# Performance work log

Hardware: AMD Instinct MI355X
Metric: run time of the kernel (lower is better)

## Reference

```python
import math
import jax
import jax.numpy as jnp
from jax import lax

D_MODEL = 1024
BATCH = 8
SEQ = 4096
DEPTH = 4

CTX_LEN = 256
GRID_W = 64
N_MIXERS = 3
N_ATTN = (DEPTH + 2) // N_MIXERS
N_FNET = (DEPTH + 1) // N_MIXERS
N_RWKV = DEPTH // N_MIXERS
NORM_EPS = 1e-6

DA_HEADS = 8
DA_HEAD_DIM = D_MODEL // DA_HEADS // 2
Q_BLOCK = 128
ROPE_BASE = 10000.0
SUBLN_EPS = 1e-5

FN_GROUPS = 8
FN_GROUP_DIM = D_MODEL // FN_GROUPS

RW_HEAD_DIM = 64
RW_HEADS = D_MODEL // RW_HEAD_DIM
RW_DECAY_RANK = 64
RW_ICLR_RANK = 64
RW_GN_EPS = 64e-5


def rms_norm(x, gain, eps=NORM_EPS):
    xf = x.astype(jnp.float32)
    y = xf * lax.rsqrt(jnp.mean(xf * xf, axis=-1, keepdims=True) + eps)
    return (y * gain.astype(jnp.float32)).astype(x.dtype)


def ada_modulation(cond, w, b):
    m = jax.nn.silu(cond) @ w + b
    return jnp.split(m, 3, axis=-1)


def axial_rope_tables(n):
    rows = n // GRID_W
    row = jnp.repeat(jnp.arange(rows), GRID_W).astype(jnp.float32)
    col = jnp.tile(jnp.arange(GRID_W), rows).astype(jnp.float32)
    axis_dim = DA_HEAD_DIM // 2
    inv_freq = ROPE_BASE ** (-jnp.arange(0, axis_dim, 2, dtype=jnp.float32) / axis_dim)
    ang = jnp.stack([row[:, None] * inv_freq, col[:, None] * inv_freq], axis=1)
    return jnp.cos(ang), jnp.sin(ang)


def apply_axial_rope(t, cos, sin):
    quarter = DA_HEAD_DIM // 4
    tf = t.astype(jnp.float32).reshape(t.shape[:-1] + (2, 2, quarter))
    t1, t2 = tf[..., 0, :], tf[..., 1, :]
    c = cos[:, None, None]
    s = sin[:, None, None]
    out = jnp.stack([t1 * c - t2 * s, t2 * c + t1 * s], axis=-2)
    return out.reshape(t.shape).astype(t.dtype)


def diff_attend(q, k, v, lam):
    s = jnp.einsum('bqhzd,bkhzd->bhzqk', q, k).astype(jnp.float32)
    p = jax.nn.softmax(s, axis=-1)
    a = p[:, :, 0] - lam * p[:, :, 1]
    return jnp.einsum('bhqk,bkhe->bqhe', a.astype(v.dtype), v)


def diff_attention(h_lat, h_ctx, cos, sin, w_in, lam_q, lam_k, subln_gain, w_out, lambda_init, need_ctx_out):
    B, N, D = h_lat.shape
    H, d = DA_HEADS, DA_HEAD_DIM
    scale = d ** -0.5

    def project(h):
        L = h.shape[1]
        q, k, v, z = jnp.split(h @ w_in, 4, axis=-1)
        return (q.reshape(B, L, H, 2, d) * scale, k.reshape(B, L, H, 2, d),
                v.reshape(B, L, H, 2 * d), z)

    q_l, k_l, v_l, z_l = project(h_lat)
    q_c, k_c, v_c, z_c = project(h_ctx)
    q_l = apply_axial_rope(q_l, cos, sin)
    k_l = apply_axial_rope(k_l, cos, sin)
    lq = lam_q.astype(jnp.float32)
    lk = lam_k.astype(jnp.float32)
    lam = jnp.exp(jnp.sum(lq[0] * lk[0])) - jnp.exp(jnp.sum(lq[1] * lk[1])) + lambda_init

    def finish(o, z):
        L = o.shape[1]
        of = o.astype(jnp.float32)
        of = of * lax.rsqrt(jnp.mean(of * of, axis=-1, keepdims=True) + SUBLN_EPS)
        of = of * subln_gain.astype(jnp.float32) * (1.0 - lambda_init)
        return (of.reshape(B, L, D).astype(z.dtype) * jax.nn.silu(z)) @ w_out

    k_all = jnp.concatenate([k_c, k_l], axis=1)
    v_all = jnp.concatenate([v_c, v_l], axis=1)
    n_blocks = N // Q_BLOCK
    q_blocks = q_l.reshape(B, n_blocks, Q_BLOCK, H, 2, d).swapaxes(0, 1)
    o_l = lax.map(lambda qb: diff_attend(qb, k_all, v_all, lam), q_blocks)
    o_l = o_l.swapaxes(0, 1).reshape(B, N, H, 2 * d)
    y_l = finish(o_l, z_l)
    y_c = finish(diff_attend(q_c, k_c, v_c, lam), z_c) if need_ctx_out else None
    return y_l, y_c


def fourier_mix(h, w_in, w_group, w_out):
    B, L, D = h.shape
    u, z = jnp.split(h @ w_in, 2, axis=-1)
    ug = u.astype(jnp.float32).reshape(B, L, FN_GROUPS, FN_GROUP_DIM)
    f = jnp.fft.fftn(ug, axes=(1, 3), norm='ortho').real.astype(h.dtype)
    y = jnp.einsum('blgc,gce->blge', f, w_group).reshape(B, L, D)
    return (y * jax.nn.silu(z)) @ w_out


def centred_shift(s):
    sp = jnp.pad(s, ((0, 0), (1, 1), (0, 0)))
    return 0.5 * (sp[:, :-2] + sp[:, 2:])


def rwkv7_features(h, w_in, mu, w0, w_up, a0, a_up, k_k, k_a):
    B, L, D = h.shape
    p = h @ w_in
    s, z = p[..., :-D], p[..., -D:]
    s = s + mu * (centred_shift(s) - s)
    r, k, v = s[..., :D], s[..., D:2 * D], s[..., 2 * D:3 * D]
    wd = s[..., 3 * D:3 * D + 2 * RW_DECAY_RANK].reshape(B, L, 2, RW_DECAY_RANK)
    ad = s[..., 3 * D + 2 * RW_DECAY_RANK:].reshape(B, L, 2, RW_ICLR_RANK)
    w_pre = (w0 + jnp.einsum('blzr,zrd->blzd', jnp.tanh(wd), w_up)).astype(jnp.float32)
    decay = jnp.exp(-jnp.exp(-jax.nn.softplus(-w_pre) - 0.5))
    a = jax.nn.sigmoid((a0 + jnp.einsum('blzr,zrd->blzd', ad, a_up)).astype(jnp.float32))
    kk = (k * k_k).astype(jnp.float32).reshape(B, L, RW_HEADS, RW_HEAD_DIM)
    kk = (kk * lax.rsqrt(jnp.sum(kk * kk, axis=-1, keepdims=True) + 1e-12)).reshape(B, L, D)
    k_dir = k.astype(jnp.float32)[:, :, None] * (1.0 + (a - 1.0) * k_a.astype(jnp.float32))
    b = kk[:, :, None] * a
    return r.astype(jnp.float32), v.astype(jnp.float32), z, decay, kk, k_dir, b


def to_scan_layout(t):
    B, L = t.shape[:2]
    t = jnp.stack([t[:, :, 0], jnp.flip(t[:, :, 1], axis=1)], axis=0)
    return t.transpose(2, 0, 1, 3).reshape(L, 2, B, RW_HEADS, RW_HEAD_DIM)


def wkv7_step(S, inp):
    r, w, k, v, a, b = inp
    sa = jnp.einsum('zbhij,zbhj->zbhi', S, a)
    S = S * w[..., None, :] + sa[..., :, None] * b[..., None, :] + v[..., :, None] * k[..., None, :]
    return S, jnp.einsum('zbhij,zbhj->zbhi', S, r)


def wkv7_bidirectional(S0, r, decay, k_dir, v, kk, b):
    both = lambda t: jnp.stack([t, t], axis=2)
    seqs = (to_scan_layout(both(r)), to_scan_layout(decay), to_scan_layout(k_dir),
            to_scan_layout(both(v)), to_scan_layout(both(-kk)), to_scan_layout(b))
    S, y = lax.scan(wkv7_step, S0, seqs)
    y = y[:, 0] + jnp.flip(y[:, 1], axis=0)
    return S, y.transpose(1, 0, 2, 3)


def rwkv7_output(y, r, k_dir, v, z, r_k, ln_w, ln_b, w_out):
    B, L = y.shape[:2]
    yc = y - jnp.mean(y, axis=-1, keepdims=True)
    yn = yc * lax.rsqrt(jnp.mean(yc * yc, axis=-1, keepdims=True) + RW_GN_EPS)
    yn = yn.reshape(B, L, D_MODEL) * ln_w.astype(jnp.float32) + ln_b.astype(jnp.float32)
    heads = lambda t: t.reshape(B, L, RW_HEADS, RW_HEAD_DIM)
    bonus = jnp.sum(heads(r * jnp.mean(k_dir, axis=2) * r_k.astype(jnp.float32)), axis=-1, keepdims=True) * heads(v)
    o = (yn + bonus.reshape(B, L, D_MODEL)).astype(z.dtype) * jax.nn.silu(z)
    return o @ w_out


def rwkv7_mix(h_lat, h_ctx, w_in, mu, w0, w_up, a0, a_up, k_k, k_a, r_k, ln_w, ln_b, w_out, need_ctx_out):
    B = h_lat.shape[0]
    r_c, v_c, z_c, dec_c, kk_c, kd_c, b_c = rwkv7_features(h_ctx, w_in, mu, w0, w_up, a0, a_up, k_k, k_a)
    r_l, v_l, z_l, dec_l, kk_l, kd_l, b_l = rwkv7_features(h_lat, w_in, mu, w0, w_up, a0, a_up, k_k, k_a)
    S0 = jnp.zeros((2, B, RW_HEADS, RW_HEAD_DIM, RW_HEAD_DIM), jnp.float32)
    S_c, y_c = wkv7_bidirectional(S0, r_c, dec_c, kd_c, v_c, kk_c, b_c)
    _, y_l = wkv7_bidirectional(S_c, r_l, dec_l, kd_l, v_l, kk_l, b_l)
    out_l = rwkv7_output(y_l, r_l, kd_l, v_l, z_l, r_k, ln_w, ln_b, w_out)
    out_c = rwkv7_output(y_c, r_c, kd_c, v_c, z_c, r_k, ln_w, ln_b, w_out) if need_ctx_out else None
    return out_l, out_c


def setup_inputs(seed: int = 0) -> dict:
    key = jax.random.key(seed)
    ks = iter(jax.random.split(key, 32))
    D = D_MODEL
    R_ALL = 2 * RW_DECAY_RANK + 2 * RW_ICLR_RANK

    def nrm(shape, scale):
        return jax.random.normal(next(ks), shape, jnp.float32) * scale

    inputs = {}
    inputs['x'] = nrm((BATCH, SEQ, D), 1.0)
    inputs['c'] = nrm((BATCH, D), 1.0)
    inputs['ctx'] = nrm((BATCH, CTX_LEN, D), 1.0)
    inputs['c_ctx'] = nrm((D,), 1.0)
    inputs['norm_gain'] = 1.0 + nrm((DEPTH, D), 0.02)
    inputs['ada_w'] = nrm((DEPTH, D, 3 * D), 0.3 * D ** -0.5)
    inputs['ada_b'] = nrm((DEPTH, 3 * D), 0.02)
    inputs['final_gain'] = 1.0 + nrm((D,), 0.02)
    inputs['da_w_in'] = nrm((N_ATTN, D, 4 * D), D ** -0.5)
    inputs['da_lam_q'] = nrm((N_ATTN, 2, DA_HEAD_DIM), 0.1)
    inputs['da_lam_k'] = nrm((N_ATTN, 2, DA_HEAD_DIM), 0.1)
    inputs['da_subln_gain'] = 1.0 + nrm((N_ATTN, 2 * DA_HEAD_DIM), 0.02)
    inputs['da_w_out'] = nrm((N_ATTN, D, D), D ** -0.5)
    inputs['fn_w_in'] = nrm((N_FNET, D, 2 * D), D ** -0.5)
    inputs['fn_w_group'] = nrm((N_FNET, FN_GROUPS, FN_GROUP_DIM, FN_GROUP_DIM), FN_GROUP_DIM ** -0.5)
    inputs['fn_w_out'] = nrm((N_FNET, D, D), D ** -0.5)
    inputs['rw_w_in'] = nrm((N_RWKV, D, 4 * D + R_ALL), D ** -0.5)
    inputs['rw_mu'] = jax.random.uniform(next(ks), (N_RWKV, 3 * D + R_ALL), jnp.float32, 0.0, 1.0)
    inputs['rw_w0'] = jax.random.uniform(next(ks), (N_RWKV, 2, D), jnp.float32, -6.5, -1.5)
    inputs['rw_w_up'] = nrm((N_RWKV, 2, RW_DECAY_RANK, D), 0.1)
    inputs['rw_a0'] = nrm((N_RWKV, 2, D), 0.1)
    inputs['rw_a_up'] = nrm((N_RWKV, 2, RW_ICLR_RANK, D), RW_ICLR_RANK ** -0.5)
    inputs['rw_k_k'] = 0.85 + nrm((N_RWKV, D), 0.02)
    inputs['rw_k_a'] = 1.0 + nrm((N_RWKV, D), 0.02)
    inputs['rw_r_k'] = nrm((N_RWKV, D), 0.1)
    inputs['rw_ln_w'] = 1.0 + nrm((N_RWKV, D), 0.02)
    inputs['rw_ln_b'] = nrm((N_RWKV, D), 0.02)
    inputs['rw_w_out'] = nrm((N_RWKV, D, D), D ** -0.5)
    return inputs


def reference(x, c, ctx, c_ctx, norm_gain, ada_w, ada_b, final_gain,
              da_w_in, da_lam_q, da_lam_k, da_subln_gain, da_w_out,
              fn_w_in, fn_w_group, fn_w_out,
              rw_w_in, rw_mu, rw_w0, rw_w_up, rw_a0, rw_a_up, rw_k_k, rw_k_a, rw_r_k,
              rw_ln_w, rw_ln_b, rw_w_out):
    cos, sin = axial_rope_tables(x.shape[1])
    x_lat, x_ctx = x, ctx
    for i in range(DEPTH):
        last = i == DEPTH - 1
        kind = i % N_MIXERS
        j = i // N_MIXERS
        sh, sc, gt = ada_modulation(c, ada_w[i], ada_b[i])
        sh_c, sc_c, gt_c = ada_modulation(c_ctx, ada_w[i], ada_b[i])
        h_lat = rms_norm(x_lat, norm_gain[i]) * (1.0 + sc[:, None, :]) + sh[:, None, :]
        h_ctx = rms_norm(x_ctx, norm_gain[i]) * (1.0 + sc_c) + sh_c
        if kind == 0:
            lambda_init = 0.8 - 0.6 * math.exp(-0.3 * i)
            y_lat, y_ctx = diff_attention(h_lat, h_ctx, cos, sin, da_w_in[j], da_lam_q[j], da_lam_k[j],
                                          da_subln_gain[j], da_w_out[j], lambda_init, not last)
        elif kind == 1:
            y_lat = fourier_mix(h_lat, fn_w_in[j], fn_w_group[j], fn_w_out[j])
            y_ctx = None if last else fourier_mix(h_ctx, fn_w_in[j], fn_w_group[j], fn_w_out[j])
# ... rest of the reference not shown
```

## Files before the change

kernel.hip:

```cpp
#include <hip/hip_runtime.h>
#include <hip/hip_cooperative_groups.h>
#include <cstdio>
#include <cstdint>
#include <cmath>
namespace cg = cooperative_groups;

constexpr int TL = 32768, TCX = 2048, TT = TL + TCX, DM = 1024;
constexpr float QK_C2 = 0.125f * 1.4426950408889634f;
typedef float f32x2_t __attribute__((ext_vector_type(2)));
typedef __bf16 bf16x2_t __attribute__((ext_vector_type(2)));
__device__ __forceinline__ unsigned pkbf(float lo, float hi) { f32x2_t v = {lo, hi}; bf16x2_t b = __builtin_convertvector(v, bf16x2_t); return __builtin_bit_cast(unsigned, b); }
__device__ __forceinline__ float bflo(unsigned u) { return __uint_as_float(u << 16); }
__device__ __forceinline__ float bfhi(unsigned u) { return __uint_as_float(u & 0xffff0000u); }
__device__ __forceinline__ float bf1(unsigned short u) { return __uint_as_float(((unsigned)u) << 16); }
__device__ __forceinline__ float silu_f(float z) { return z * __builtin_amdgcn_rcpf(1.f + __expf(-z)); }
__device__ __forceinline__ int opaque_tid() { int t = threadIdx.x; asm volatile("" : "+v"(t)); return t; }
namespace pg8 {
#define PG8_LAS __attribute__((address_space(3)))
typedef unsigned short bf16_t;
typedef short bf16x8 __attribute__((ext_vector_type(8)));
typedef float f32x4 __attribute__((ext_vector_type(4)));
typedef unsigned u32x4 __attribute__((ext_vector_type(4)));
constexpr int BM = 256, BK = 64, HALF = 128, HTB = HALF * BK * 2  , STAGE_BYTES = 8 * HTB, NXCD = 8, WGM = 8;

// ... 115 lines not shown
    const bf16_t* Z; bf16_t* OG; int rowbase; int L;
    __device__ __forceinline__ void operator()(const f32x4 (&acc)[2][2][4][2], const Unit& u, int wr, int wc, int fr, int fq) const {
        const int k0 = u.pm * BM + wr * 64 + fr; const int b = u.pn >> 2; const int n0 = (u.pn & 3) * 256 + wc * 32 + 8 * fq;
#pragma unroll
        for (int ai = 0; ai < 2; ++ai)
#pragma unroll
            for (int m = 0; m < 4; ++m) { const size_t R = (size_t)(rowbase + b * L + k0 + ai * HALF + m * 16);
#pragma unroll
                for (int bj = 0; bj < 2; ++bj) { const size_t off = R * 1024 + n0 + bj * HALF;
                    const u32x4 zz = *(const u32x4*)(Z + off);
                    const f32x4 v0 = acc[ai][bj][m][0], v1 = acc[ai][bj][m][1];
                    u32x4 w;
                    w.x = pkbf(v0[0] * silu_f(bflo(zz.x)), v0[1] * silu_f(bfhi(zz.x))); w.y = pkbf(v0[2] * silu_f(bflo(zz.y)), v0[3] * silu_f(bfhi(zz.y)));
                    w.z = pkbf(v1[0] * silu_f(bflo(zz.z)), v1[1] * silu_f(bfhi(zz.z))); w.w = pkbf(v1[2] * silu_f(bflo(zz.w)), v1[3] * silu_f(bfhi(zz.w)));
                    *(u32x4*)(OG + off) = w; } }
    }
};
template <class Epi, class Sched, bool ALIGN_EPI = false, bool SP2 = false>
__device__ __forceinline__ void gemm_phase(PG8_LAS unsigned char* lds, const Gemm g, const Sched& S, const Epi& E) {
    const int tid = opaque_tid(), wid = __builtin_amdgcn_readfirstlane(tid >> 6), lane = tid & 63, wr = wid >> 2, wc = wid & 3, fr = lane & 15, fq = lane >> 4;
    const int K = g.K, nt = K / BK;
    unsigned voffA[2], voffB[2];
#pragma unroll
    for (int i = 0; i < 2; ++i) { int R, C; stage_rc(tid * 16 + i * 8192, R, C); const int Rb = Epi::PERM ? ((R & ~31) + perm32(R & 31)) : R;
        voffA[i] = (unsigned)(R * K + C) * 2u; voffB[i] = (unsigned)(Rb * K + C) * 2u; }
    const size_t kstep = (size_t)(BK * 2);
    const size_t hstep = (size_t)HALF * K * 2;
    const size_t tstep = 2 * hstep;
    const unsigned ldsw = (unsigned)wid * 1024u;
    const int aoff = lds_byte(wr * 64 + fr, fq * 8), boff = lds_byte(wc * 32 + fr, fq * 8);
// ... 99 lines not shown
#undef PG8_MMA
#undef PG8_WAIT_V
#undef PG8_WAIT_L
#undef PG8_BAR
#undef PG8_SCHED
}
}
#define LAS __attribute__((address_space(3)))
namespace att {
using bf16x8 = __attribute__((ext_vector_type(8))) short;
using s16x4 = __attribute__((ext_vector_type(4))) short;
using f32x16 = __attribute__((ext_vector_type(16))) float;
using u32x4 = __attribute__((ext_vector_type(4))) unsigned;
typedef unsigned short bf16_t;
__device__ __forceinline__ int crow(int r, int hi) { return (r & 3) + 8 * (r >> 2) + 4 * hi; }
constexpr int KSLOT = 8192, VSLOT = 16384, LDS_K = 0, LDS_V = 2 * KSLOT, LDS_WS = LDS_V + 3 * VSLOT, LDS_O1 = LDS_WS + 2048;
struct Args { const bf16_t* Q; const bf16_t* K; const bf16_t* V; const bf16_t* Z; bf16_t* O; const float* gain; float lam; float oml; int n_units; };

__device__ __forceinline__ void qkt(f32x16& p0, f32x16& p1, const LAS char* Kslot, const bf16x8* qr, const f32x16& negm, int r32, int hi) {
    const LAS char* kb = Kslot + hi * 1024 + r32 * 16;
    bf16x8 kf[8];
#pragma unroll
    for (int d0 = 0; d0 < 4; ++d0) { kf[2 * d0] = *(const LAS bf16x8*)(kb + d0 * 2048); kf[2 * d0 + 1] = *(const LAS bf16x8*)(kb + d0 * 2048 + 512); }
    asm volatile("s_waitcnt lgkmcnt(0)" ::: "memory"); __builtin_amdgcn_sched_barrier(0);
    p0 = __builtin_amdgcn_mfma_f32_32x32x16_bf16(kf[0], qr[0], negm, 0, 0, 0); p1 = __builtin_amdgcn_mfma_f32_32x32x16_bf16(kf[1], qr[0], negm, 0, 0, 0);
#pragma unroll
    for (int d0 = 1; d0 < 4; ++d0) { p0 = __builtin_amdgcn_mfma_f32_32x32x16_bf16(kf[2 * d0], qr[d0], p0, 0, 0, 0); p1 = __builtin_amdgcn_mfma_f32_32x32x16_bf16(kf[2 * d0 + 1], qr[d0], p1, 0, 0, 0); }
}
__device__ __forceinline__ float rowmax(const f32x16& p0, const f32x16& p1) {
    float a = fmaxf(p0[0], p1[0]);
#pragma unroll
    for (int r = 1; r < 16; ++r) a = fmaxf(a, fmaxf(p0[r], p1[r]));
    auto rr = __builtin_amdgcn_permlane32_swap(__float_as_uint(a), __float_as_uint(a), false, false);
    return fmaxf(__uint_as_float(rr[0]), __uint_as_float(rr[1]));
}
#define ATT_VRD(buf, d0) do { _Pragma("unroll") for (int ks = 0; ks < 4; ++ks) { \
        asm volatile("ds_read_b64_tr_b16 %0,%1 offset:%c2" : "=&v"(lo[buf][ks]) : "v"(vb), "i"((d0) * 4096 + ks * 1024) : "memory"); \
        asm volatile("ds_read_b64_tr_b16 %0,%1 offset:%c2" : "=&v"(hi[buf][ks]) : "v"(vb), "i"((d0) * 4096 + ks * 1024 + 512) : "memory"); } } while (0)
#define ATT_PK(b, k) (bf16x8){lo[b][k][0], lo[b][k][1], lo[b][k][2], lo[b][k][3], hi[b][k][0], hi[b][k][1], hi[b][k][2], hi[b][k][3]}
#define ATT_MM2(da, db) do { \
// ... 23 lines not shown
    const bf16_t* Qw = A.Q + (size_t)(qrow0 + wid * 32 + r32) * 1024 + h * 128 + z * 64;
    bf16x8 qr[4];
#pragma unroll
    for (int d0 = 0; d0 < 4; ++d0) qr[d0] = *(const bf16x8*)(Qw + d0 * 16 + hi * 8);
    const bf16_t* Kh = A.K + h * 128 + z * 64 + wid * 8 + (size_t)lane * 1024;
    const int pc0 = wid, pc1 = wid + 8;
    const bf16_t* Vh0 = A.V + h * 128 + (pc0 >> 2) * 32 + (lane & 3) * 8 + (size_t)(16 * (pc0 & 3) + (lane >> 2)) * 1024;
    const bf16_t* Vh1 = A.V + h * 128 + (pc1 >> 2) * 32 + (lane & 3) * 8 + (size_t)(16 * (pc1 & 3) + (lane >> 2)) * 1024;
    const int ctxrow = TL + b * 256, latrow = b * 4096;
#define ATT_TROW(t) ((isctx || (t) < 4) ? (ctxrow + 64 * (t)) : (latrow + 64 * ((t) - 4)))
#define ATT_DMA(t, slot, vslot) do { const size_t ro_ = (size_t)ATT_TROW(t) * 1024; \
        __builtin_amdgcn_global_load_lds((const unsigned*)(Kh + ro_), (LAS unsigned*)(shm + LDS_K + (slot) * KSLOT + wid * 1024), 16, 0, 0); \
        __builtin_amdgcn_global_load_lds((const unsigned*)(Vh0 + ro_), (LAS unsigned*)(shm + LDS_V + (vslot) * VSLOT + pc0 * 1024), 16, 0, 0); \
        __builtin_amdgcn_global_load_lds((const unsigned*)(Vh1 + ro_), (LAS unsigned*)(shm + LDS_V + (vslot) * VSLOT + pc1 * 1024), 16, 0, 0); } while (0)
    float mhat = 0.f, l_reg = 0.f;
    f32x16 negm = f32x16{};
#pragma unroll
    for (int d = 0; d < 4; ++d) o[d] = f32x16{};
    const bool pathB = wid >= 4;
    u32x4 pw0 = {0u, 0u, 0u, 0u}, pw1 = pw0, pw2 = pw0, pw3 = pw0;
    int vs_cur = 0, vs_prev = 2;
    ATT_DMA(0, 0, 0);
#pragma unroll 1
    for (int t = 0; t <= NT; ++t) {
        asm volatile("s_waitcnt vmcnt(0) lgkmcnt(0)\n\ts_barrier" ::: "memory");
        const int vs_next = (vs_cur == 2) ? 0 : vs_cur + 1;
        if (t + 1 < NT) ATT_DMA(t + 1, (t + 1) & 1, vs_next);
        if (pathB && t > 0) pv(o, vb0 + vs_prev * VSLOT, __builtin_bit_cast(bf16x8, pw0), __builtin_bit_cast(bf16x8, pw1), __builtin_bit_cast(bf16x8, pw2), __builtin_bit_cast(bf16x8, pw3));
        if (t < NT) {
            f32x16 p0, p1;
            qkt(p0, p1, shm + LDS_K + (t & 1) * KSLOT, qr, negm, r32, hi);
            const float rm = rowmax(p0, p1);
            if (t == 0 || __any(rm > 8.f)) {
                const float dl = (t == 0) ? rm : fmaxf(rm, 0.f); mhat += dl;
#pragma unroll
                for (int r = 0; r < 16; ++r) { p0[r] -= dl; p1[r] -= dl; negm[r] = -mhat; }
                if (t > 0) {
                    const float f = __builtin_amdgcn_exp2f(-dl); l_reg *= f;
                    if (hi == 0) wsf[r32] = f;
                    asm volatile("s_waitcnt lgkmcnt(0)" ::: "memory");
#pragma unroll
                    for (int r = 0; r < 16; ++r) { const float fr_ = wsf[crow(r, hi)];
#pragma unroll
                        for (int d = 0; d < 4; ++d) o[d][r] *= fr_; }
                    asm volatile("s_waitcnt lgkmcnt(0)" ::: "memory");
                }
            }
            f32x2_t sacc = {0.f, 0.f};
#pragma unroll
            for (int r = 0; r < 16; r += 2) { p0[r] = __builtin_amdgcn_exp2f(p0[r]); p0[r + 1] = __builtin_amdgcn_exp2f(p0[r + 1]); p1[r] = __builtin_amdgcn_exp2f(p1[r]); p1[r + 1] = __builtin_amdgcn_exp2f(p1[r + 1]);
                sacc += (f32x2_t){p0[r], p0[r + 1]}; sacc += (f32x2_t){p1[r], p1[r + 1]}; }
            l_reg += sacc.x + sacc.y;
            pw0 = (u32x4){pkbf(p0[0], p0[1]), pkbf(p0[2], p0[3]), pkbf(p0[4], p0[5]), pkbf(p0[6], p0[7])};
            pw1 = (u32x4){pkbf(p0[8], p0[9]), pkbf(p0[10], p0[11]), pkbf(p0[12], p0[13]), pkbf(p0[14], p0[15])};
            pw2 = (u32x4){pkbf(p1[0], p1[1]), pkbf(p1[2], p1[3]), pkbf(p1[4], p1[5]), pkbf(p1[6], p1[7])};
            pw3 = (u32x4){pkbf(p1[8], p1[9]), pkbf(p1[10], p1[11]), pkbf(p1[12], p1[13]), pkbf(p1[14], p1[15])};
            __builtin_amdgcn_sched_barrier(0);
            if (!pathB) pv(o, vb0 + vs_cur * VSLOT, __builtin_bit_cast(bf16x8, pw0), __builtin_bit_cast(bf16x8, pw1), __builtin_bit_cast(bf16x8, pw2), __builtin_bit_cast(bf16x8, pw3));
        }
        vs_prev = vs_cur; vs_cur = vs_next;
    }
    asm volatile("s_waitcnt lgkmcnt(0)\n\ts_barrier" ::: "memory");
#undef ATT_DMA
#undef ATT_TROW
    { auto rr = __builtin_amdgcn_permlane32_swap(__float_as_uint(l_reg), __float_as_uint(l_reg), false, false); l_reg = __uint_as_float(rr[0]) + __uint_as_float(rr[1]); }
    asm volatile("s_waitcnt lgkmcnt(0)" ::: "memory");
    if (hi == 0) wsf[32 + r32] = l_reg;
    asm volatile("s_waitcnt lgkmcnt(0)" ::: "memory");
#pragma unroll
    for (int r = 0; r < 16; ++r) { const float rl = 1.0f / wsf[32 + crow(r, hi)];
#pragma unroll
        for (int d = 0; d < 4; ++d) o[d][r] *= rl; }
    asm volatile("s_waitcnt lgkmcnt(0)" ::: "memory");
}
__device__ __forceinline__ void attn_unit(const Args& A, int b, int h, int qb, bool isctx, LAS char* shm) {
// ... 39 lines not shown
        const bool isctx = u >= 1024; const int bh = isctx ? (u - 1024) : (u >> 4); const int qb = isctx ? 0 : (u & 15);
        attn_unit(A, bh >> 3, bh & 7, qb, isctx, shm);
        asm volatile("s_waitcnt vmcnt(0) lgkmcnt(0)\n\ts_barrier" ::: "memory");
    }
}
}
typedef unsigned short bf16_t;
typedef float f32x4 __attribute__((ext_vector_type(4)));
typedef unsigned u32x4 __attribute__((ext_vector_type(4)));
typedef unsigned u32x2 __attribute__((ext_vector_type(2)));
constexpr size_t MiB = 1u << 20;
constexpr size_t WS_CTL = 0, WS_MOD = 1 * MiB, WS_ROPE = 1 * MiB + 512 * 1024, WS_BZ = 2 * MiB;
constexpr size_t WS_WDAIN = 9 * MiB, WS_WDAOUT = 25 * MiB, WS_WFNT = 29 * MiB, WS_WFNZ = 33 * MiB, WS_WFNOUT = 35 * MiB, WS_WRWIN = 37 * MiB, WS_WRWOUT = 46 * MiB;
constexpr size_t WS_XC = 48 * MiB, WS_HB = 56 * MiB, WS_BIG = 124 * MiB;
constexpr size_t WS_Q = WS_BIG, WS_K = WS_BIG + 68 * MiB, WS_V = WS_BIG + 136 * MiB, WS_Z = WS_BIG + 204 * MiB;
constexpr size_t WS_ATL = WS_BIG, WS_ATC = WS_BIG + 128 * MiB, WS_ZB = WS_BIG + 136 * MiB, WS_DFTL = 396 * MiB, WS_DFTC = 460 * MiB;
constexpr size_t WS_P = WS_BIG, WS_Y1 = 413 * MiB, WS_END = 482 * MiB;
constexpr int RWN = 4352;
constexpr int LDS_BYTES = 147456;

struct Params { const float* in[28]; float* out; unsigned char* ws; };

__device__ __forceinline__ float wave_sum(float v) {
#pragma unroll
    for (int o = 1; o < 64; o <<= 1) v += __shfl_xor(v, o);
    return v;
}
__device__ __forceinline__ void tr_item(const float* W, int ldw, int N, bf16_t* WT, int ldt, LAS float* scr, int item, int lane) {
    const int nblk = N / 32, kb = item / nblk, nb = item % nblk, k0 = 64 * kb, n0 = 32 * nb;
#pragma unroll 8
    for (int i = 0; i < 32; ++i) { const int kk = 2 * i + (lane >> 5); scr[kk * 33 + (lane & 31)] = W[(size_t)(k0 + kk) * ldw + n0 + (lane & 31)]; }
// ... 49 lines not shown
            for (int i = 0; i < 16; ++i) acc[i] = 0.f;
            for (int c = 0; c < 128; ++c) { const float a = win[kin * 129 + c];
#pragma unroll
                for (int i = 0; i < 16; ++i) acc[i] += a * Wcs[c * 128 + eg * 16 + i]; }
            bf16_t* WT = (bf16_t*)(ws + WS_WFNT);
#pragma unroll
            for (int i = 0; i < 16; ++i) WT[(size_t)(cs * 1024 + g * 128 + eg * 16 + i) * 1024 + kq * 64 + kin] = (bf16_t)(pkbf(acc[i], 0.f) & 0xffffu);
        }
        __syncthreads();
    }
    {
        LAS float* tc = (LAS float*)lds; LAS float* ts = (LAS float*)(lds + 16384);
        for (int j = tid; j < 4096; j += 512) { float s, c; sincospif((float)j / 2048.f, &s, &c); tc[j] = c; ts[j] = -s; }
        __syncthreads();
        bf16_t* DL = (bf16_t*)(ws + WS_DFTL); bf16_t* DC = (bf16_t*)(ws + WS_DFTC);
        for (int k = bid; k < 4096; k += G) {
            const int l0 = tid * 8; float c8[8], s8[8];
#pragma unroll
            for (int i = 0; i < 8; ++i) { const int idx = (k * (l0 + i)) & 4095; c8[i] = tc[idx] * 0.015625f; s8[i] = ts[idx] * 0.015625f; }
            u32x4 o; o.x = pkbf(c8[0], c8[1]); o.y = pkbf(c8[2], c8[3]); o.z = pkbf(c8[4], c8[5]); o.w = pkbf(c8[6], c8[7]);
            *(u32x4*)(DL + (size_t)k * 8192 + l0) = o;
            o.x = pkbf(s8[0], s8[1]); o.y = pkbf(s8[2], s8[3]); o.z = pkbf(s8[4], s8[5]); o.w = pkbf(s8[6], s8[7]);
            *(u32x4*)(DL + (size_t)k * 8192 + 4096 + l0) = o;
        }
        for (int k = bid; k < 256; k += G) {
            if (tid < 64) { const int cs = tid >> 5, l0 = (tid & 31) * 8; float v8[8];
#pragma unroll
                for (int i = 0; i < 8; ++i) { const int idx = ((k * (l0 + i)) & 255) * 16; v8[i] = (cs ? ts[idx] : tc[idx]) * 0.0625f; }
                u32x4 o; o.x = pkbf(v8[0], v8[1]); o.y = pkbf(v8[2], v8[3]); o.z = pkbf(v8[4], v8[5]); o.w = pkbf(v8[6], v8[7]);
                *(u32x4*)(DC + (size_t)k * 512 + cs * 256 + l0) = o; }
        }
        __syncthreads();
    }
    {
        LAS float* sc = (LAS float*)lds; LAS float* red = (LAS float*)(lds + 40960);
        bool have = false;
        for (int it = bid; it < 192; it += G) {
            if (!have) { for (int idx = tid; idx < 9216; idx += 512) { const int r = idx >> 10, k = idx & 1023; const float cv = r < 8 ? p.in[1][r * 1024 + k] : p.in[3][k]; sc[idx] = cv / (1.f + __expf(-cv)); } have = true; __syncthreads(); }
// ... 31 lines not shown
#pragma unroll
        for (int j = 0; j < 4; ++j) { const int col = 4 * lane + 256 * j; const f32x4 g4 = *(const f32x4*)(gain + col), sh = *(const f32x4*)(mr + col), sc = *(const f32x4*)(mr + 1024 + col);
            const f32x4 y = v[j] * rstd * g4 * (sc + 1.f) + sh; u32x2 o; o.x = pkbf(y.x, y.y); o.y = pkbf(y.z, y.w);
            *(u32x2*)(Hb + (size_t)row * 1024 + col) = o; }
    }
}
__device__ __forceinline__ void final_phase(float* x, const float* gain, int G, int bid) {
    const int tid_ = opaque_tid(); const int lane = tid_ & 63, wid = tid_ >> 6;
    for (int row = bid * 8 + wid; row < TL; row += G * 8) {
        float* src = x + (size_t)row * 1024; f32x4 v[4]; float ss = 0.f;
#pragma unroll
        for (int j = 0; j < 4; ++j) { v[j] = *(const f32x4*)(src + 4 * lane + 256 * j); ss += (v[j].x * v[j].x + v[j].y * v[j].y) + (v[j].z * v[j].z + v[j].w * v[j].w); }
        const float rstd = rsqrtf(wave_sum(ss) * (1.f / 1024.f) + 1e-6f);
#pragma unroll
        for (int j = 0; j < 4; ++j) { const int col = 4 * lane + 256 * j; const f32x4 g4 = *(const f32x4*)(gain + col); *(f32x4*)(src + col) = v[j] * rstd * g4; }
    }
}
__device__ __forceinline__ void sh8(const bf16_t* P, size_t row, int co, bool hm, bool hp, const float* mu, float* out) {
    const u32x4 z4 = {0u, 0u, 0u, 0u};
    const u32x4 c0 = *(const u32x4*)(P + row * RWN + co);
    const u32x4 cm = hm ? *(const u32x4*)(P + (row - 1) * RWN + co) : z4;
    const u32x4 cp = hp ? *(const u32x4*)(P + (row + 1) * RWN + co) : z4;
    const f32x4 m0 = *(const f32x4*)(mu + co), m1 = *(const f32x4*)(mu + co + 4);
#pragma unroll
    for (int i = 0; i < 4; ++i) {
        const float a0 = bflo(c0[i]), a1 = bfhi(c0[i]);
        const float n0 = 0.5f * (bflo(cm[i]) + bflo(cp[i])), n1 = 0.5f * (bfhi(cm[i]) + bfhi(cp[i]));
        const float mu0 = (2 * i < 4) ? m0[(2 * i) & 3] : m1[(2 * i) & 3], mu1 = (2 * i + 1 < 4) ? m0[(2 * i + 1) & 3] : m1[(2 * i + 1) & 3];
        out[2 * i] = a0 + mu0 * (n0 - a0); out[2 * i + 1] = a1 + mu1 * (n1 - a1);
    }
// ... 280 lines not shown
    float* mod = (float*)(ws + WS_MOD);
    const float* ropeC = (const float*)(ws + WS_ROPE); const float* ropeS = ropeC + 1024;
    bf16_t* Hb = (bf16_t*)(ws + WS_HB);
    float* XC = (float*)(ws + WS_XC);
    const float* x_in = p.in[0]; const float* ctx_in = p.in[2];
        const float* xl = layer == 0 ? x_in : p.out; const float* xc = layer == 0 ? ctx_in : XC;
        const float* modl = mod + (size_t)layer * 9 * 3072;
        ph_phase(xl, xc, p.in[4] + layer * 1024, modl, Hb, G, bid);
        GRID_SYNC();
        const int Mout = (layer == 3) ? TL : TT;
        const bf16_t* Wout;
        if constexpr (layer == 0 || layer == 3) {
            const int j = layer == 0 ? 0 : 1;
            pg8::EpiAttnIn E{(bf16_t*)(ws + WS_Q), (bf16_t*)(ws + WS_K), (bf16_t*)(ws + WS_V), (bf16_t*)(ws + WS_Z), ropeC, ropeS};
            GEMM_PHASE_EpiAttnIn(pg8::EpiAttnIn, Hb, ws + WS_WDAIN + (size_t)j * 8 * MiB, TT, 4096, 1024, E);
            GRID_SYNC();
            float lam;
            { const int lane = opaque_tid() & 63; const float* lq = p.in[9] + j * 128; const float* lk = p.in[10] + j * 128;
              const float s0 = wave_sum(lq[lane] * lk[lane]), s1 = wave_sum(lq[64 + lane] * lk[64 + lane]);
              const float li = 0.8f - 0.6f * expf(-0.3f * (float)layer); lam = expf(s0) - expf(s1) + li;
              att::Args A{(const bf16_t*)(ws + WS_Q), (const bf16_t*)(ws + WS_K), (const bf16_t*)(ws + WS_V), (const bf16_t*)(ws + WS_Z), Hb, p.in[11] + j * 128, lam, 1.f - li, layer == 3 ? 1024 : 1088};
#ifndef SKIP_ATT
              att::attn_phase(A, lds, G, bid);
#endif
#ifdef PROBE_ATT2
              att::attn_phase(A, lds, G, bid);
#endif
            }
            GRID_SYNC();
            Wout = (const bf16_t*)(ws + WS_WDAOUT + (size_t)j * 2 * MiB);
        } else if constexpr (layer == 1) {
            { pg8::EpiFnT E{(bf16_t*)(ws + WS_ATL), (bf16_t*)(ws + WS_ATC)};
              GEMM_PHASE_EpiFnT(pg8::EpiFnT, ws + WS_WFNT, Hb, 2048, TT, 1024, E); }
            { pg8::EpiPlain E{(bf16_t*)(ws + WS_ZB), 1024};
              GEMM_PHASE_EpiPlain(pg8::EpiPlain, Hb, ws + WS_WFNZ, TT, 1024, 1024, E); }
            GRID_SYNC();
            { pg8::EpiDft E{(const bf16_t*)(ws + WS_ZB), Hb, 0, 4096};
              GEMM_PHASE_EpiDft(pg8::EpiDft, ws + WS_DFTL, ws + WS_ATL, 4096, 8192, 8192, E); }
            { pg8::EpiDft E{(const bf16_t*)(ws + WS_ZB), Hb, TL, 256};
              GEMM_PHASE_EpiDft(pg8::EpiDft, ws + WS_DFTC, ws + WS_ATC, 256, 8192, 512, E); }
            GRID_SYNC();
            Wout = (const bf16_t*)(ws + WS_WFNOUT);
        } else {
            { pg8::EpiPlain E{(bf16_t*)(ws + WS_P), RWN};
              GEMM_PHASE_EpiPlain(pg8::EpiPlain, Hb, ws + WS_WRWIN, TT, RWN, 1024, E); }
            GRID_SYNC();
            RwArgs A{(const bf16_t*)(ws + WS_P), Hb, (bf16_t*)(ws + WS_Y1), (float*)(ws + WS_BZ), p.in[17], p.in[18], p.in[19], p.in[20], p.in[21], p.in[22], p.in[23], p.in[24]};
#ifndef SKIP_SCAN
            rwkv_scan(A, lds, G, bid);
#endif
#ifdef PROBE_SCAN2
            rwkv_scan(A, lds, G, bid);
#endif
// ... 56 lines not shown
```

Before: 6.444 ms.

## Fold real DFT symmetry into half-size GEMMs and software-pipeline attention QK

The FNet inverse DFT over the 4096-length sequence now uses cos/sin symmetry. A fold pass combines mirrored rows, the DFT table shrinks to 2048x2048 cos and sin halves, and two half-K GEMMs run, with a symmetric epilogue writing outputs k and 4096-k. This roughly halves the MFMA work of the large DFT GEMM but adds a fold pass, an extra grid sync and a new scratch buffer. Separately, the attention loop is restructured to compute the next tile's QK^T while the current tile's softmax and PV run, using a 3-slot K ring and scheduling hints. This replaces the previous wave-split pathB scheme and costs more registers.

Measured after the change: 6.214 ms. 1.04x faster.

```diff
diff --git a/kernel.hip b/kernel.hip
--- a/kernel.hip
+++ b/kernel.hip
@@ -153,6 +153,36 @@
                     w.x = pkbf(v0[0] * silu_f(bflo(zz.x)), v0[1] * silu_f(bfhi(zz.x))); w.y = pkbf(v0[2] * silu_f(bflo(zz.y)), v0[3] * silu_f(bfhi(zz.y)));
                     w.z = pkbf(v1[0] * silu_f(bflo(zz.z)), v1[1] * silu_f(bfhi(zz.z))); w.w = pkbf(v1[2] * silu_f(bflo(zz.w)), v1[3] * silu_f(bfhi(zz.w)));
                     *(u32x4*)(OG + off) = w; } }
+    }
+};
+struct EpiDftSym {
+    static constexpr bool PERM = true, AFTER_DRAIN = false;
+    const bf16_t* Pb; const float* TA; const bf16_t* Z; bf16_t* OG;
+    __device__ __forceinline__ void operator()(const f32x4 (&acc)[2][2][4][2], const Unit& u, int wr, int wc, int fr, int fq) const {
+        const int k0 = u.pm * BM + wr * 64 + fr; const int b = u.pn >> 2; const int c0 = u.pn * BM + wc * 32 + 8 * fq; const int n0 = c0 & 1023;
+#pragma unroll
+        for (int bj = 0; bj < 2; ++bj) {
+            const f32x4 t0 = *(const f32x4*)(TA + c0 + bj * HALF), t1 = *(const f32x4*)(TA + c0 + bj * HALF + 4);
+#pragma unroll
+            for (int ai = 0; ai < 2; ++ai)
+#pragma unroll
+                for (int m = 0; m < 4; ++m) { const int k = k0 + ai * HALF + m * 16; const float sg = (k & 1) ? -1.f : 1.f;
+                    const u32x4 pp = *(const u32x4*)(Pb + (size_t)k * 8192 + c0 + bj * HALF);
+                    const f32x4 q0 = acc[ai][bj][m][0], q1 = acc[ai][bj][m][1];
+                    float pt[8];
+                    pt[0] = bflo(pp.x) + sg * t0[0]; pt[1] = bfhi(pp.x) + sg * t0[1]; pt[2] = bflo(pp.y) + sg * t0[2]; pt[3] = bfhi(pp.y) + sg * t0[3];
+                    pt[4] = bflo(pp.z) + sg * t1[0]; pt[5] = bfhi(pp.z) + sg * t1[1]; pt[6] = bflo(pp.w) + sg * t1[2]; pt[7] = bfhi(pp.w) + sg * t1[3];
+                    { const size_t off = (size_t)(b * 4096 + k) * 1024 + n0 + bj * HALF; const u32x4 zz = *(const u32x4*)(Z + off); u32x4 w;
+                      w.x = pkbf((pt[0] - q0[0]) * silu_f(bflo(zz.x)), (pt[1] - q0[1]) * silu_f(bfhi(zz.x))); w.y = pkbf((pt[2] - q0[2]) * silu_f(bflo(zz.y)), (pt[3] - q0[3]) * silu_f(bfhi(zz.y)));
+                      w.z = pkbf((pt[4] - q1[0]) * silu_f(bflo(zz.z)), (pt[5] - q1[1]) * silu_f(bfhi(zz.z))); w.w = pkbf((pt[6] - q1[2]) * silu_f(bflo(zz.w)), (pt[7] - q1[3]) * silu_f(bfhi(zz.w)));
+                      *(u32x4*)(OG + off) = w; }
+                    if (k >= 1) { const size_t off = (size_t)(b * 4096 + 4096 - k) * 1024 + n0 + bj * HALF; const u32x4 zz = *(const u32x4*)(Z + off); u32x4 w;
+                      w.x = pkbf((pt[0] + q0[0]) * silu_f(bflo(zz.x)), (pt[1] + q0[1]) * silu_f(bfhi(zz.x))); w.y = pkbf((pt[2] + q0[2]) * silu_f(bflo(zz.y)), (pt[3] + q0[3]) * silu_f(bfhi(zz.y)));
+                      w.z = pkbf((pt[4] + q1[0]) * silu_f(bflo(zz.z)), (pt[5] + q1[1]) * silu_f(bfhi(zz.z))); w.w = pkbf((pt[6] + q1[2]) * silu_f(bflo(zz.w)), (pt[7] + q1[3]) * silu_f(bfhi(zz.w)));
+                      *(u32x4*)(OG + off) = w; }
+                    asm volatile("" ::: "memory");
+                }
+        }
     }
 };
 template <class Epi, class Sched, bool ALIGN_EPI = false, bool SP2 = false>
@@ -282,7 +312,7 @@
 using u32x4 = __attribute__((ext_vector_type(4))) unsigned;
 typedef unsigned short bf16_t;
 __device__ __forceinline__ int crow(int r, int hi) { return (r & 3) + 8 * (r >> 2) + 4 * hi; }
-constexpr int KSLOT = 8192, VSLOT = 16384, LDS_K = 0, LDS_V = 2 * KSLOT, LDS_WS = LDS_V + 3 * VSLOT, LDS_O1 = LDS_WS + 2048;
+constexpr int KSLOT = 8192, VSLOT = 16384, LDS_K = 0, LDS_V = 3 * KSLOT, LDS_WS = LDS_V + 3 * VSLOT, LDS_O1 = LDS_WS + 2048;
 struct Args { const bf16_t* Q; const bf16_t* K; const bf16_t* V; const bf16_t* Z; bf16_t* O; const float* gain; float lam; float oml; int n_units; };
 
 __device__ __forceinline__ void qkt(f32x16& p0, f32x16& p1, const LAS char* Kslot, const bf16x8* qr, const f32x16& negm, int r32, int hi) {
@@ -292,6 +322,17 @@
     for (int d0 = 0; d0 < 4; ++d0) { kf[2 * d0] = *(const LAS bf16x8*)(kb + d0 * 2048); kf[2 * d0 + 1] = *(const LAS bf16x8*)(kb + d0 * 2048 + 512); }
     asm volatile("s_waitcnt lgkmcnt(0)" ::: "memory"); __builtin_amdgcn_sched_barrier(0);
     p0 = __builtin_amdgcn_mfma_f32_32x32x16_bf16(kf[0], qr[0], negm, 0, 0, 0); p1 = __builtin_amdgcn_mfma_f32_32x32x16_bf16(kf[1], qr[0], negm, 0, 0, 0);
+#pragma unroll
+    for (int d0 = 1; d0 < 4; ++d0) { p0 = __builtin_amdgcn_mfma_f32_32x32x16_bf16(kf[2 * d0], qr[d0], p0, 0, 0, 0); p1 = __builtin_amdgcn_mfma_f32_32x32x16_bf16(kf[2 * d0 + 1], qr[d0], p1, 0, 0, 0); }
+}
+__device__ __forceinline__ void kload(bf16x8* kf, const LAS char* Kslot, int r32, int hi) {
+    const LAS char* kb = Kslot + hi * 1024 + r32 * 16;
+#pragma unroll
+    for (int d0 = 0; d0 < 4; ++d0) { kf[2 * d0] = *(const LAS bf16x8*)(kb + d0 * 2048); kf[2 * d0 + 1] = *(const LAS bf16x8*)(kb + d0 * 2048 + 512); }
+}
+__device__ __forceinline__ void qk_mm(f32x16& p0, f32x16& p1, const bf16x8* kf, const bf16x8* qr) {
+    const f32x16 z = f32x16{};
+    p0 = __builtin_amdgcn_mfma_f32_32x32x16_bf16(kf[0], qr[0], z, 0, 0, 0); p1 = __builtin_amdgcn_mfma_f32_32x32x16_bf16(kf[1], qr[0], z, 0, 0, 0);
 #pragma unroll
     for (int d0 = 1; d0 < 4; ++d0) { p0 = __builtin_amdgcn_mfma_f32_32x32x16_bf16(kf[2 * d0], qr[d0], p0, 0, 0, 0); p1 = __builtin_amdgcn_mfma_f32_32x32x16_bf16(kf[2 * d0 + 1], qr[d0], p1, 0, 0, 0); }
 }
@@ -345,51 +386,57 @@
         __builtin_amdgcn_global_load_lds((const unsigned*)(Vh0 + ro_), (LAS unsigned*)(shm + LDS_V + (vslot) * VSLOT + pc0 * 1024), 16, 0, 0); \
         __builtin_amdgcn_global_load_lds((const unsigned*)(Vh1 + ro_), (LAS unsigned*)(shm + LDS_V + (vslot) * VSLOT + pc1 * 1024), 16, 0, 0); } while (0)
     float mhat = 0.f, l_reg = 0.f;
-    f32x16 negm = f32x16{};
 #pragma unroll
     for (int d = 0; d < 4; ++d) o[d] = f32x16{};
-    const bool pathB = wid >= 4;
-    u32x4 pw0 = {0u, 0u, 0u, 0u}, pw1 = pw0, pw2 = pw0, pw3 = pw0;
-    int vs_cur = 0, vs_prev = 2;
     ATT_DMA(0, 0, 0);
+    if (NT > 1) ATT_DMA(1, 1, 1);
+    asm volatile("s_waitcnt vmcnt(0) lgkmcnt(0)\n\ts_barrier" ::: "memory");
+    f32x16 sc0, sc1;
+    { bf16x8 kf[8]; kload(kf, shm + LDS_K, r32, hi); qk_mm(sc0, sc1, kf, qr); }
+    if (NT > 2) ATT_DMA(2, 2, 2);
+    int sl_cur = 0;
 #pragma unroll 1
-    for (int t = 0; t <= NT; ++t) {
-        asm volatile("s_waitcnt vmcnt(0) lgkmcnt(0)\n\ts_barrier" ::: "memory");
-        const int vs_next = (vs_cur == 2) ? 0 : vs_cur + 1;
-        if (t + 1 < NT) ATT_DMA(t + 1, (t + 1) & 1, vs_next);
-        if (pathB && t > 0) pv(o, vb0 + vs_prev * VSLOT, __builtin_bit_cast(bf16x8, pw0), __builtin_bit_cast(bf16x8, pw1), __builtin_bit_cast(bf16x8, pw2), __builtin_bit_cast(bf16x8, pw3));
-        if (t < NT) {
-            f32x16 p0, p1;
-            qkt(p0, p1, shm + LDS_K + (t & 1) * KSLOT, qr, negm, r32, hi);
-            const float rm = rowmax(p0, p1);
-            if (t == 0 || __any(rm > 8.f)) {
-                const float dl = (t == 0) ? rm : fmaxf(rm, 0.f); mhat += dl;
-#pragma unroll
-                for (int r = 0; r < 16; ++r) { p0[r] -= dl; p1[r] -= dl; negm[r] = -mhat; }
-                if (t > 0) {
-                    const float f = __builtin_amdgcn_exp2f(-dl); l_reg *= f;
-                    if (hi == 0) wsf[r32] = f;
-                    asm volatile("s_waitcnt lgkmcnt(0)" ::: "memory");
-#pragma unroll
-                    for (int r = 0; r < 16; ++r) { const float fr_ = wsf[crow(r, hi)];
-#pragma unroll
-                        for (int d = 0; d < 4; ++d) o[d][r] *= fr_; }
-                    asm volatile("s_waitcnt lgkmcnt(0)" ::: "memory");
-                }
-            }
-            f32x2_t sacc = {0.f, 0.f};
-#pragma unroll
-            for (int r = 0; r < 16; r += 2) { p0[r] = __builtin_amdgcn_exp2f(p0[r]); p0[r + 1] = __builtin_amdgcn_exp2f(p0[r + 1]); p1[r] = __builtin_amdgcn_exp2f(p1[r]); p1[r + 1] = __builtin_amdgcn_exp2f(p1[r + 1]);
-                sacc += (f32x2_t){p0[r], p0[r + 1]}; sacc += (f32x2_t){p1[r], p1[r + 1]}; }
-            l_reg += sacc.x + sacc.y;
-            pw0 = (u32x4){pkbf(p0[0], p0[1]), pkbf(p0[2], p0[3]), pkbf(p0[4], p0[5]), pkbf(p0[6], p0[7])};
-            pw1 = (u32x4){pkbf(p0[8], p0[9]), pkbf(p0[10], p0[11]), pkbf(p0[12], p0[13]), pkbf(p0[14], p0[15])};
-            pw2 = (u32x4){pkbf(p1[0], p1[1]), pkbf(p1[2], p1[3]), pkbf(p1[4], p1[5]), pkbf(p1[6], p1[7])};
-            pw3 = (u32x4){pkbf(p1[8], p1[9]), pkbf(p1[10], p1[11]), pkbf(p1[12], p1[13]), pkbf(p1[14], p1[15])};
-            __builtin_amdgcn_sched_barrier(0);
-            if (!pathB) pv(o, vb0 + vs_cur * VSLOT, __builtin_bit_cast(bf16x8, pw0), __builtin_bit_cast(bf16x8, pw1), __builtin_bit_cast(bf16x8, pw2), __builtin_bit_cast(bf16x8, pw3));
-        }
-        vs_prev = vs_cur; vs_cur = vs_next;
+    for (int t = 0; t < NT; ++t) {
+        const int sl_n1 = (sl_cur == 2) ? 0 : sl_cur + 1;
+        if (t > 0) {
+            asm volatile("s_waitcnt vmcnt(0) lgkmcnt(0)\n\ts_barrier" ::: "memory");
+            const int sl_p2 = (sl_cur == 0) ? 2 : sl_cur - 1;
+            if (t + 2 < NT) ATT_DMA(t + 2, sl_p2, sl_p2);
+        }
+        bf16x8 kf[8];
+        kload(kf, shm + LDS_K + sl_n1 * KSLOT, r32, hi);
+        const float rm = rowmax(sc0, sc1);
+        if (t == 0) { mhat = rm; }
+        else if (__any(rm - mhat > 8.f)) {
+            const float dl = fmaxf(rm - mhat, 0.f); mhat += dl;
+            const float f = __builtin_amdgcn_exp2f(-dl); l_reg *= f;
+            if (hi == 0) wsf[r32] = f;
+            asm volatile("s_waitcnt lgkmcnt(0)" ::: "memory");
+#pragma unroll
+            for (int r = 0; r < 16; ++r) { const float fr_ = wsf[crow(r, hi)];
+#pragma unroll
+                for (int d = 0; d < 4; ++d) o[d][r] *= fr_; }
+            asm volatile("s_waitcnt lgkmcnt(0)" ::: "memory");
+        }
+        __builtin_amdgcn_sched_barrier(0);
+        f32x16 pn0, pn1;
+        qk_mm(pn0, pn1, kf, qr);
+        f32x2_t sacc = {0.f, 0.f};
+#pragma unroll
+        for (int r = 0; r < 16; r += 2) { sc0[r] = __builtin_amdgcn_exp2f(sc0[r] - mhat); sc0[r + 1] = __builtin_amdgcn_exp2f(sc0[r + 1] - mhat); sc1[r] = __builtin_amdgcn_exp2f(sc1[r] - mhat); sc1[r + 1] = __builtin_amdgcn_exp2f(sc1[r + 1] - mhat);
+            sacc += (f32x2_t){sc0[r], sc0[r + 1]}; sacc += (f32x2_t){sc1[r], sc1[r + 1]}; }
+        l_reg += sacc.x + sacc.y;
+        u32x4 pw0, pw1, pw2, pw3;
+        pw0 = (u32x4){pkbf(sc0[0], sc0[1]), pkbf(sc0[2], sc0[3]), pkbf(sc0[4], sc0[5]), pkbf(sc0[6], sc0[7])};
+        pw1 = (u32x4){pkbf(sc0[8], sc0[9]), pkbf(sc0[10], sc0[11]), pkbf(sc0[12], sc0[13]), pkbf(sc0[14], sc0[15])};
+        pw2 = (u32x4){pkbf(sc1[0], sc1[1]), pkbf(sc1[2], sc1[3]), pkbf(sc1[4], sc1[5]), pkbf(sc1[6], sc1[7])};
+        pw3 = (u32x4){pkbf(sc1[8], sc1[9]), pkbf(sc1[10], sc1[11]), pkbf(sc1[12], sc1[13]), pkbf(sc1[14], sc1[15])};
+#pragma unroll
+        for (int i = 0; i < 8; ++i) { __builtin_amdgcn_sched_group_barrier(0x008, 1, 0); __builtin_amdgcn_sched_group_barrier(0x002, 14, 0); }
+        __builtin_amdgcn_sched_barrier(0);
+        pv(o, vb0 + sl_cur * VSLOT, __builtin_bit_cast(bf16x8, pw0), __builtin_bit_cast(bf16x8, pw1), __builtin_bit_cast(bf16x8, pw2), __builtin_bit_cast(bf16x8, pw3));
+        sc0 = pn0; sc1 = pn1;
+        sl_cur = sl_n1;
     }
     asm volatile("s_waitcnt lgkmcnt(0)\n\ts_barrier" ::: "memory");
 #undef ATT_DMA
@@ -459,7 +506,7 @@
 constexpr size_t WS_WDAIN = 9 * MiB, WS_WDAOUT = 25 * MiB, WS_WFNT = 29 * MiB, WS_WFNZ = 33 * MiB, WS_WFNOUT = 35 * MiB, WS_WRWIN = 37 * MiB, WS_WRWOUT = 46 * MiB;
 constexpr size_t WS_XC = 48 * MiB, WS_HB = 56 * MiB, WS_BIG = 124 * MiB;
 constexpr size_t WS_Q = WS_BIG, WS_K = WS_BIG + 68 * MiB, WS_V = WS_BIG + 136 * MiB, WS_Z = WS_BIG + 204 * MiB;
-constexpr size_t WS_ATL = WS_BIG, WS_ATC = WS_BIG + 128 * MiB, WS_ZB = WS_BIG + 136 * MiB, WS_DFTL = 396 * MiB, WS_DFTC = 460 * MiB;
+constexpr size_t WS_ATL = WS_BIG, WS_ATC = WS_BIG + 128 * MiB, WS_ZB = WS_BIG + 136 * MiB, WS_DFTL = 396 * MiB, WS_DFTC = 460 * MiB, WS_FOLD = WS_BIG + 204 * MiB;
 constexpr size_t WS_P = WS_BIG, WS_Y1 = 413 * MiB, WS_END = 482 * MiB;
 constexpr int RWN = 4352;
 constexpr int LDS_BYTES = 147456;
@@ -539,14 +586,12 @@
         for (int j = tid; j < 4096; j += 512) { float s, c; sincospif((float)j / 2048.f, &s, &c); tc[j] = c; ts[j] = -s; }
         __syncthreads();
         bf16_t* DL = (bf16_t*)(ws + WS_DFTL); bf16_t* DC = (bf16_t*)(ws + WS_DFTC);
-        for (int k = bid; k < 4096; k += G) {
-            const int l0 = tid * 8; float c8[8], s8[8];
-#pragma unroll
-            for (int i = 0; i < 8; ++i) { const int idx = (k * (l0 + i)) & 4095; c8[i] = tc[idx] * 0.015625f; s8[i] = ts[idx] * 0.015625f; }
-            u32x4 o; o.x = pkbf(c8[0], c8[1]); o.y = pkbf(c8[2], c8[3]); o.z = pkbf(c8[4], c8[5]); o.w = pkbf(c8[6], c8[7]);
-            *(u32x4*)(DL + (size_t)k * 8192 + l0) = o;
-            o.x = pkbf(s8[0], s8[1]); o.y = pkbf(s8[2], s8[3]); o.z = pkbf(s8[4], s8[5]); o.w = pkbf(s8[6], s8[7]);
-            *(u32x4*)(DL + (size_t)k * 8192 + 4096 + l0) = o;
+        for (int k = bid; k < 2048; k += G) {
+            const int j0 = (tid & 255) * 8; const bool sn = tid >= 256; float v8[8];
+#pragma unroll
+            for (int i = 0; i < 8; ++i) { const int idx = (k * (j0 + i)) & 4095; v8[i] = (sn ? -ts[idx] : tc[idx]) * 0.015625f; }
+            u32x4 o; o.x = pkbf(v8[0], v8[1]); o.y = pkbf(v8[2], v8[3]); o.z = pkbf(v8[4], v8[5]); o.w = pkbf(v8[6], v8[7]);
+            *(u32x4*)(DL + (sn ? (size_t)2048 * 2048 : (size_t)0) + (size_t)k * 2048 + j0) = o;
         }
         for (int k = bid; k < 256; k += G) {
             if (tid < 64) { const int cs = tid >> 5, l0 = (tid & 31) * 8; float v8[8];
@@ -608,6 +653,40 @@
         const float rstd = rsqrtf(wave_sum(ss) * (1.f / 1024.f) + 1e-6f);
 #pragma unroll
         for (int j = 0; j < 4; ++j) { const int col = 4 * lane + 256 * j; const f32x4 g4 = *(const f32x4*)(gain + col); *(f32x4*)(src + col) = v[j] * rstd * g4; }
+    }
+}
+__device__ __forceinline__ void fnet_fold(const bf16_t* ATL, bf16_t* E, bf16_t* O, float* TA, const bf16_t* Z, bf16_t* OG, int G, int bid) {
+    const int tid_ = opaque_tid(); const int lane = tid_ & 63, wid = tid_ >> 6;
+    for (int row = bid * 8 + wid; row < 8192; row += G * 8) {
+        const bf16_t* a1 = ATL + (size_t)row * 8192; const bf16_t* a2 = a1 + 4096; bf16_t* e = E + (size_t)row * 2048; bf16_t* od = O + (size_t)row * 2048;
+        float alt = 0.f;
+#pragma unroll 2
+        for (int it = 0; it < 4; ++it) {
+            const int j0 = (it * 64 + lane) * 8;
+            const u32x4 x = *(const u32x4*)(a1 + j0), y = *(const u32x4*)(a2 + j0);
+            const int mb = 4096 - j0 - 8;
+            const u32x4 xm = *(const u32x4*)(a1 + mb), ym = *(const u32x4*)(a2 + mb);
+            const unsigned short xe = (j0 == 0) ? (unsigned short)0 : a1[4096 - j0], ye = (j0 == 0) ? (unsigned short)0 : a2[4096 - j0];
+            float fa[8], fs[8], ma[8], ms[8];
+#pragma unroll
+            for (int i = 0; i < 4; ++i) { fa[2 * i] = bflo(x[i]); fa[2 * i + 1] = bfhi(x[i]); fs[2 * i] = bflo(y[i]); fs[2 * i + 1] = bfhi(y[i]);
+                ma[2 * i] = bflo(xm[i]); ma[2 * i + 1] = bfhi(xm[i]); ms[2 * i] = bflo(ym[i]); ms[2 * i + 1] = bfhi(ym[i]); }
+            float oc[8], os[8];
+            oc[0] = fa[0] + bf1(xe); os[0] = fs[0] - bf1(ye);
+#pragma unroll
+            for (int i = 1; i < 8; ++i) { oc[i] = fa[i] + ma[8 - i]; os[i] = fs[i] - ms[8 - i]; }
+            if (j0 == 0) { oc[0] = fa[0]; os[0] = 0.f; }
+            u32x4 o; o.x = pkbf(oc[0], oc[1]); o.y = pkbf(oc[2], oc[3]); o.z = pkbf(oc[4], oc[5]); o.w = pkbf(oc[6], oc[7]);
+            *(u32x4*)(e + j0) = o;
+            alt += (bflo(o.x) - bfhi(o.x)) + (bflo(o.y) - bfhi(o.y)) + (bflo(o.z) - bfhi(o.z)) + (bflo(o.w) - bfhi(o.w));
+            o.x = pkbf(os[0], os[1]); o.y = pkbf(os[2], os[3]); o.z = pkbf(os[4], os[5]); o.w = pkbf(os[6], os[7]);
+            *(u32x4*)(od + j0) = o;
+        }
+        alt = wave_sum(alt);
+        if (lane == 0) { const float amid = bf1(a1[2048]); TA[row] = amid * 0.015625f;
+            const int b = row >> 10, n = row & 1023; const size_t off = (size_t)(b * 4096 + 2048) * 1024 + n;
+            const float yv = (alt + amid) * 0.015625f * silu_f(bf1(Z[off]));
+            OG[off] = (bf16_t)(pkbf(yv, 0.f) & 0xffffu); }
     }
 }
 __device__ __forceinline__ void sh8(const bf16_t* P, size_t row, int co, bool hm, bool hp, const float* mu, float* out) {
@@ -918,6 +997,9 @@
             const int j = layer == 0 ? 0 : 1;
             pg8::EpiAttnIn E{(bf16_t*)(ws + WS_Q), (bf16_t*)(ws + WS_K), (bf16_t*)(ws + WS_V), (bf16_t*)(ws + WS_Z), ropeC, ropeS};
             GEMM_PHASE_EpiAttnIn(pg8::EpiAttnIn, Hb, ws + WS_WDAIN + (size_t)j * 8 * MiB, TT, 4096, 1024, E);
+#ifdef PROBE_GIN2
+            GEMM_PHASE_EpiAttnIn(pg8::EpiAttnIn, Hb, ws + WS_WDAIN + (size_t)j * 8 * MiB, TT, 4096, 1024, E);
+#endif
             GRID_SYNC();
             float lam;
             { const int lane = opaque_tid() & 63; const float* lq = p.in[9] + j * 128; const float* lk = p.in[10] + j * 128;
@@ -939,8 +1021,13 @@
             { pg8::EpiPlain E{(bf16_t*)(ws + WS_ZB), 1024};
               GEMM_PHASE_EpiPlain(pg8::EpiPlain, Hb, ws + WS_WFNZ, TT, 1024, 1024, E); }
             GRID_SYNC();
-            { pg8::EpiDft E{(const bf16_t*)(ws + WS_ZB), Hb, 0, 4096};
-              GEMM_PHASE_EpiDft(pg8::EpiDft, ws + WS_DFTL, ws + WS_ATL, 4096, 8192, 8192, E); }
+            fnet_fold((const bf16_t*)(ws + WS_ATL), (bf16_t*)(ws + WS_FOLD), (bf16_t*)(ws + WS_FOLD + 32 * MiB), (float*)(ws + WS_BZ), (const bf16_t*)(ws + WS_ZB), Hb, G, bid);
+            GRID_SYNC();
+            { pg8::EpiPlain E{(bf16_t*)(ws + WS_ATL), 8192};
+              GEMM_PHASE_EpiPlain(pg8::EpiPlain, ws + WS_DFTL, ws + WS_FOLD, 2048, 8192, 2048, E); }
+            GRID_SYNC();
+            { pg8::EpiDftSym E{(const bf16_t*)(ws + WS_ATL), (const float*)(ws + WS_BZ), (const bf16_t*)(ws + WS_ZB), Hb};
+              GEMM_PHASE(pg8::EpiDftSym, ws + WS_DFTL + 8 * MiB, ws + WS_FOLD + 32 * MiB, 2048, 8192, 2048, E); }
             { pg8::EpiDft E{(const bf16_t*)(ws + WS_ZB), Hb, TL, 256};
               GEMM_PHASE_EpiDft(pg8::EpiDft, ws + WS_DFTC, ws + WS_ATC, 256, 8192, 512, E); }
             GRID_SYNC();
```
